# Performance work log

Measured on AMD Instinct MI355X. Metric: run time of the kernel, lower is better.

Reference implementation:

```python
"""Hybrid decoder residual block: parallel Mamba-2 SSD mixer and differential attention, merged by per-channel sigmoid gates (Griffin-style), followed by a SwiGLU FFN. Sandwich RMSNorm around both sub-layers.

Inputs:
  x          (BATCH, SEQ, D_MODEL) float32 residual stream
  positions  (BATCH, SEQ) int32 absolute token positions (used by partial rotary)
  per-layer parameters stacked on a leading DEPTH axis
Output:
  (BATCH, SEQ, D_MODEL) float32
"""
import math
import jax, jax.numpy as jnp
from jax import lax

D_MODEL = 1024
BATCH = 8
SEQ = 2048
DEPTH = 1

SSM_EXPAND = 2
SSM_D_INNER = SSM_EXPAND * D_MODEL
SSM_HEAD_DIM = 64
SSM_N_HEADS = SSM_D_INNER // SSM_HEAD_DIM
SSM_N_GROUPS = 4
SSM_HEADS_PER_GROUP = SSM_N_HEADS // SSM_N_GROUPS
SSM_D_STATE = 128
SSM_CONV = 4
SSM_CHUNK = 128
SSM_CONV_DIM = SSM_D_INNER + 2 * SSM_N_GROUPS * SSM_D_STATE

ATT_HEAD_DIM = 64
ATT_N_HEADS = D_MODEL // (2 * ATT_HEAD_DIM)
ATT_V_DIM = 2 * ATT_HEAD_DIM
ATT_Q_BLOCK = 128
ROPE_THETA = 500000.0
ROPE_DIM = ATT_HEAD_DIM // 4

FFN_HIDDEN = ((8 * D_MODEL + 3 * 256 - 1) // (3 * 256)) * 256

RMS_EPS = 1e-6

Z_END = SSM_D_INNER
XBC_END = Z_END + SSM_CONV_DIM
DT_END = XBC_END + SSM_N_HEADS
Q_END = DT_END + 2 * ATT_N_HEADS * ATT_HEAD_DIM
K_END = Q_END + 2 * ATT_N_HEADS * ATT_HEAD_DIM
V_END = K_END + ATT_N_HEADS * ATT_V_DIM
IN_COLS = V_END + 2 * D_MODEL


def rmsnorm(x, w):
    xf = x.astype(jnp.float32)
    y = xf * lax.rsqrt(jnp.mean(xf * xf, axis=-1, keepdims=True) + RMS_EPS)
    return (y * w.astype(jnp.float32)).astype(x.dtype)


def rope_partial(x, positions):
    half = ROPE_DIM // 2
    inv_freq = ROPE_THETA ** (-jnp.arange(0, ROPE_DIM, 2, dtype=jnp.float32) / ROPE_DIM)
    ang = positions.astype(jnp.float32)[..., None] * inv_freq
    cos = jnp.cos(ang)[:, :, None, :]
    sin = jnp.sin(ang)[:, :, None, :]
    x1 = x[..., :half].astype(jnp.float32)
    x2 = x[..., half:ROPE_DIM].astype(jnp.float32)
    rot = jnp.concatenate([x1 * cos - x2 * sin, x2 * cos + x1 * sin], axis=-1)
    return jnp.concatenate([rot.astype(x.dtype), x[..., ROPE_DIM:]], axis=-1)


def causal_depthwise_conv(u, w, b):
    out = lax.conv_general_dilated(
        u, w[:, None, :].astype(u.dtype), window_strides=(1,), padding=[(SSM_CONV - 1, 0)],
        dimension_numbers=("NWC", "WIO", "NWC"), feature_group_count=u.shape[-1])
    return out + b


def ssd_chunked(xh, dt, A, Bm, Cm):
    b, S = xh.shape[0], xh.shape[1]
    nc = S // SSM_CHUNK
    G, R, P, N = SSM_N_GROUPS, SSM_HEADS_PER_GROUP, SSM_HEAD_DIM, SSM_D_STATE
    xdt = (xh * dt[..., None]).reshape(b, nc, SSM_CHUNK, G, R, P)
    dA = (dt * A).reshape(b, nc, SSM_CHUNK, G, R)
    Bc = Bm.reshape(b, nc, SSM_CHUNK, G, N)
    Cc = Cm.reshape(b, nc, SSM_CHUNK, G, N)
    a_cs = jnp.cumsum(dA, axis=2)
    causal = jnp.tril(jnp.ones((SSM_CHUNK, SSM_CHUNK), dtype=bool))
    seg = a_cs[:, :, :, None] - a_cs[:, :, None, :]
    decay = jnp.exp(jnp.where(causal[None, None, :, :, None, None], seg, -jnp.inf))
    cb = jnp.einsum("bclgn,bcsgn->bclsg", Cc, Bc)
    y_diag = jnp.einsum("bclsg,bclsgr,bcsgrp->bclgrp", cb, decay, xdt)
    decay_to_end = jnp.exp(a_cs[:, :, -1:] - a_cs)
    chunk_states = jnp.einsum("bclgn,bclgr,bclgrp->bcgrpn", Bc, decay_to_end, xdt)
    chunk_decay = jnp.exp(a_cs[:, :, -1])

    def step(h, inp):
        st, dec = inp
        return h * dec[..., None, None] + st, h

    h0 = jnp.zeros((b, G, R, P, N), dtype=chunk_states.dtype)
    _, h_in = lax.scan(step, h0, (jnp.moveaxis(chunk_states, 1, 0), jnp.moveaxis(chunk_decay, 1, 0)))
    h_in = jnp.moveaxis(h_in, 0, 1)
    y_off = jnp.einsum("bclgn,bcgrpn,bclgr->bclgrp", Cc, h_in, jnp.exp(a_cs))
    return (y_diag + y_off).reshape(b, S, SSM_N_HEADS, P)


def mamba2_mixer(z, xbc, dt_raw, conv_w, conv_b, dt_bias, a_log, d_skip, norm_w):
    b, S, _ = z.shape
    xbc = jax.nn.silu(causal_depthwise_conv(xbc, conv_w, conv_b))
    xs, Bm, Cm = jnp.split(xbc, [SSM_D_INNER, SSM_D_INNER + SSM_N_GROUPS * SSM_D_STATE], axis=-1)
    xh = xs.reshape(b, S, SSM_N_HEADS, SSM_HEAD_DIM)
    Bm = Bm.reshape(b, S, SSM_N_GROUPS, SSM_D_STATE)
    Cm = Cm.reshape(b, S, SSM_N_GROUPS, SSM_D_STATE)
    dt = jax.nn.softplus((dt_raw + dt_bias).astype(jnp.float32))
    A = -jnp.exp(a_log.astype(jnp.float32))
    y = ssd_chunked(xh, dt, A, Bm, Cm) + xh * d_skip[:, None]
    y = y.reshape(b, S, SSM_D_INNER) * jax.nn.silu(z)
    g = y.reshape(b, S, SSM_N_GROUPS, SSM_D_INNER // SSM_N_GROUPS).astype(jnp.float32)
    g = g * lax.rsqrt(jnp.mean(g * g, axis=-1, keepdims=True) + RMS_EPS)
    return (g.reshape(b, S, SSM_D_INNER) * norm_w.astype(jnp.float32)).astype(z.dtype)


def diff_attention(q, k, v, positions, lam_q1, lam_k1, lam_q2, lam_k2, subln_w, lam_init):
    b, S, _ = q.shape
    H, d = ATT_N_HEADS, ATT_HEAD_DIM
    q = rope_partial(q.reshape(b, S, 2 * H, d), positions).reshape(b, S, H, 2, d)
    k = rope_partial(k.reshape(b, S, 2 * H, d), positions).reshape(b, S, H, 2, d)
    v = v.reshape(b, S, H, ATT_V_DIM)
    lam = (jnp.exp(jnp.sum(lam_q1.astype(jnp.float32) * lam_k1.astype(jnp.float32)))
           - jnp.exp(jnp.sum(lam_q2.astype(jnp.float32) * lam_k2.astype(jnp.float32))) + lam_init)
    nb = S // ATT_Q_BLOCK
    qb = (q * (d ** -0.5)).reshape(b, nb, ATT_Q_BLOCK, H, 2, d).transpose(1, 0, 2, 3, 4, 5)
    key_pos = jnp.arange(S)

    def block(args):
        qi, i = args
        s = jnp.einsum("bqhmd,bkhmd->bhmqk", qi, k).astype(jnp.float32)
        q_pos = i * ATT_Q_BLOCK + jnp.arange(ATT_Q_BLOCK)
        mask = key_pos[None, :] <= q_pos[:, None]
        p = jax.nn.softmax(jnp.where(mask, s, -jnp.inf), axis=-1)
        w = p[:, :, 0] - lam * p[:, :, 1]
        return jnp.einsum("bhqk,bkhe->bqhe", w.astype(v.dtype), v)

    o = lax.map(block, (qb, jnp.arange(nb)))
    o = o.transpose(1, 0, 2, 3, 4).reshape(b, S, H, ATT_V_DIM)
    o = rmsnorm(o, subln_w) * (1.0 - lam_init)
    return o.reshape(b, S, H * ATT_V_DIM)


def setup_inputs(seed: int = 0) -> dict:
    key = jax.random.key(seed)
    ks = jax.random.split(key, 24)
    f32 = jnp.float32

    def nrm(k, shape, scale):
        return jax.random.normal(k, shape, f32) * scale

    def gain(k, n):
        return 1.0 + 0.02 * jax.random.normal(k, (DEPTH, n), f32)

    x = jax.random.normal(ks[0], (BATCH, SEQ, D_MODEL), f32)
    offsets = jax.random.randint(ks[1], (BATCH, 1), 0, 4096, dtype=jnp.int32)
    positions = jnp.arange(SEQ, dtype=jnp.int32)[None, :] + offsets
    u = jax.random.uniform(ks[5], (DEPTH, SSM_N_HEADS), f32)
    dt0 = jnp.exp(u * (math.log(0.1) - math.log(0.001)) + math.log(0.001))
    dt_bias = dt0 + jnp.log(-jnp.expm1(-dt0))
    a_log = jnp.log(jax.random.uniform(ks[6], (DEPTH, SSM_N_HEADS), f32, 1.0, 16.0))
    return {
        "x": x,
        "positions": positions,
        "w_in": nrm(ks[2], (DEPTH, D_MODEL, IN_COLS), D_MODEL ** -0.5),
        "conv_w": nrm(ks[3], (DEPTH, SSM_CONV, SSM_CONV_DIM), SSM_CONV ** -0.5),
        "conv_b": nrm(ks[4], (DEPTH, SSM_CONV_DIM), 0.02),
        "dt_bias": dt_bias,
        "a_log": a_log,
        "d_skip": 1.0 + 0.02 * jax.random.normal(ks[7], (DEPTH, SSM_N_HEADS), f32),
        "ssm_norm_w": gain(ks[8], SSM_D_INNER),
        "w_ssm_out": nrm(ks[9], (DEPTH, SSM_D_INNER, D_MODEL), SSM_D_INNER ** -0.5),
        "lam_q1": nrm(ks[10], (DEPTH, ATT_HEAD_DIM), 0.1),
        "lam_k1": nrm(ks[11], (DEPTH, ATT_HEAD_DIM), 0.1),
        "lam_q2": nrm(ks[12], (DEPTH, ATT_HEAD_DIM), 0.1),
        "lam_k2": nrm(ks[13], (DEPTH, ATT_HEAD_DIM), 0.1),
        "attn_subln_w": gain(ks[14], ATT_V_DIM),
        "w_attn_out": nrm(ks[15], (DEPTH, ATT_N_HEADS * ATT_V_DIM, D_MODEL), (ATT_N_HEADS * ATT_V_DIM) ** -0.5),
        "w_mix_out": nrm(ks[16], (DEPTH, D_MODEL, D_MODEL), D_MODEL ** -0.5),
        "norm_pre_mix": gain(ks[17], D_MODEL),
        "norm_post_mix": gain(ks[18], D_MODEL),
        "norm_pre_ffn": gain(ks[19], D_MODEL),
        "norm_post_ffn": gain(ks[20], D_MODEL),
        "w_ffn_gate": nrm(ks[21], (DEPTH, D_MODEL, FFN_HIDDEN), D_MODEL ** -0.5),
        "w_ffn_up": nrm(ks[22], (DEPTH, D_MODEL, FFN_HIDDEN), D_MODEL ** -0.5),
        "w_ffn_down": nrm(ks[23], (DEPTH, FFN_HIDDEN, D_MODEL), FFN_HIDDEN ** -0.5),
    }


def reference(x, positions, w_in, conv_w, conv_b, dt_bias, a_log, d_skip, ssm_norm_w, w_ssm_out,
              lam_q1, lam_k1, lam_q2, lam_k2, attn_subln_w, w_attn_out, w_mix_out,
              norm_pre_mix, norm_post_mix, norm_pre_ffn, norm_post_ffn,
              w_ffn_gate, w_ffn_up, w_ffn_down):
    for l in range(DEPTH):
        lam_init = 0.8 - 0.6 * math.exp(-0.3 * l)
        h = rmsnorm(x, norm_pre_mix[l])
        proj = h @ w_in[l]
        z, xbc, dt_raw, q, k, v, gate_logits = jnp.split(
            proj, [Z_END, XBC_END, DT_END, Q_END, K_END, V_END], axis=-1)
        y_ssm = mamba2_mixer(z, xbc, dt_raw, conv_w[l], conv_b[l], dt_bias[l], a_log[l],
                             d_skip[l], ssm_norm_w[l]) @ w_ssm_out[l]
        y_att = diff_attention(q, k, v, positions, lam_q1[l], lam_k1[l], lam_q2[l], lam_k2[l],
                               attn_subln_w[l], lam_init) @ w_attn_out[l]
        gates = jax.nn.sigmoid(gate_logits.astype(jnp.float32)).astype(x.dtype)
        g_ssm, g_att = jnp.split(gates, 2, axis=-1)
        mixed = (g_ssm * y_ssm + g_att * y_att) @ w_mix_out[l]
        x = x + rmsnorm(mixed, norm_post_mix[l])
        h = rmsnorm(x, norm_pre_ffn[l])
        f = (jax.nn.silu(h @ w_ffn_gate[l]) * (h @ w_ffn_up[l])) @ w_ffn_down[l]
        x = x + rmsnorm(f, norm_post_ffn[l])
    return x
```

## Files before the change

kernel.hip:

```cpp
#include <hip/hip_runtime.h>
#include <hip/hip_cooperative_groups.h>
#include <cstdio>
#include <cstdint>
namespace cg = cooperative_groups;

#define LAS __attribute__((address_space(3)))
typedef unsigned short bf16_t;
typedef short bf16x8 __attribute__((ext_vector_type(8)));
typedef short s16x4 __attribute__((ext_vector_type(4)));
typedef float f32x4 __attribute__((ext_vector_type(4)));
typedef float f32x16 __attribute__((ext_vector_type(16)));
typedef unsigned u32x4 __attribute__((ext_vector_type(4)));
typedef unsigned u32x2 __attribute__((ext_vector_type(2)));
typedef float f32x2_t __attribute__((ext_vector_type(2)));
typedef __bf16 bf16x2_t __attribute__((ext_vector_type(2)));
#define DI __device__ __forceinline__

DI int otid() { int t = threadIdx.x; asm volatile("" : "+v"(t)); return t; }
DI int oone() { int t = 1; asm volatile("" : "+s"(t)); return t; }
DI unsigned cvtpk(float lo, float hi) { f32x2_t v = {lo, hi}; bf16x2_t b = __builtin_convertvector(v, bf16x2_t); return __builtin_bit_cast(unsigned, b); }
DI float bflo(unsigned w) { return __uint_as_float(w << 16); }
DI float bfhi(unsigned w) { return __uint_as_float(w & 0xffff0000u); }
DI float silu_f(float x) { return x / (1.f + __expf(-x)); }
DI float sigmoid_f(float x) { return 1.f / (1.f + __expf(-x)); }

constexpr int T_TOK = 16384, SEQ = 2048, DM = 1024, NB = 8;
constexpr int NHS = 32, DIN = 2048, XBCW = 3072, FFH = 2816;
constexpr int N1A = 5376, N1B = 5120, NIN = N1A + N1B;
constexpr float EPS = 1e-6f;
constexpr float QSCALE = 0.125f * 1.4426950408889634f;
constexpr float LAM_INIT = 0.2f;

constexpr size_t MiB = 1u << 20;
constexpr size_t WS_ZY = 0, WS_R96 = 64 * MiB, WS_XN = 160 * MiB, WS_WIN = 192 * MiB, WS_WSSM = 213 * MiB, WS_WATT = 217 * MiB, WS_WMIX = 219 * MiB,
                 WS_WGU = 221 * MiB, WS_WDN = 232 * MiB, WS_DT = 238 * MiB, WS_ROPE = 240 * MiB, WS_BAR = 241 * MiB, WS_END = 242 * MiB;
constexpr int LDS_BYTES = 147456;

struct Params {
    const float* x; const int* pos; const float* w_in; const float* conv_w; const float* conv_b; const float* dt_bias; const float* a_log; const float* d_skip;
    const float* ssm_norm_w; const float* w_ssm_out; const float* lq1; const float* lk1; const float* lq2; const float* lk2; const float* subln_w; const float* w_attn_out;
    const float* w_mix; const float* n_pre_mix; const float* n_post_mix; const float* n_pre_ffn; const float* n_post_ffn; const float* w_gate; const float* w_up; const float* w_down;
    float* out; unsigned char* ws;
};

namespace pg8 {
#define PG8_LAS __attribute__((address_space(3)))
constexpr int BM = 256, BK = 64, HALF = 128, HTB = HALF * BK * 2, STAGE_BYTES = 8 * HTB, NXCD = 8, WGM = 8;
__host__ __device__ __forceinline__ int lds_byte(int r, int c) { const int st = (r >> 4) * 2 + (c >> 5), rr = r & 15, cc = c & 31, ob = rr * 64 + cc * 2; return st * 1024 + (ob ^ (((ob >> 9) & 1) << 5)); }
__host__ __device__ __forceinline__ void stage_rc(int b, int& R, int& C) { const int st = b / 1024, sb = b % 1024, swz = sb ^ (((sb >> 9) & 1) << 5); R = (st >> 1) * 16 + swz / 64; C = (st & 1) * 32 + (swz % 64) / 2; }
__host__ __device__ __forceinline__ int perm32(int rho) { const int n = rho >> 4, i = rho & 15; return 8 * (i >> 2) + 4 * n + (i & 3); }
struct Unit { int pm, pn; };
struct Gemm { const bf16_t* A; const bf16_t* Bt; int M, N, K, lda; };
struct StaticOrder {
    int nM, nN, nwg, G, c;
    __host__ __device__ void init(int M, int N, int G_, int c_) { nM = M / BM; nN = N / BM; nwg = nM * nN; G = G_; c = c_; }
    __host__ __device__ bool next(int i, Unit& u) const {
        const long L = (long)i * G + c; if (L >= nwg) return false;
        int wgid = (int)L; { const int q = nwg / NXCD, r = nwg % NXCD, xcd = wgid % NXCD, off = wgid / NXCD; wgid = (xcd < r ? xcd * (q + 1) : r * (q + 1) + (xcd - r) * q) + off; }
        const int nig = WGM * nN, gid = wgid / nig, fm = gid * WGM, gsz = (nM - fm) < WGM ? (nM - fm) : WGM;
        u.pm = fm + ((wgid % nig) % gsz); u.pn = (wgid % nig) / gsz; return true;
    }
};
template <class Epi, class Sched, bool ALIGN_EPI, bool SP2>
__device__ __forceinline__ void gemm_phase(PG8_LAS unsigned char* lds, const Gemm g, const Sched& S, const Epi& E) {
    const int tid = otid(), wid = __builtin_amdgcn_readfirstlane(tid >> 6), lane = tid & 63, wr = wid >> 2, wc = wid & 3, fr = lane & 15, fq = lane >> 4;
    const int K = g.K, nt = K / BK, lda = g.lda;
    unsigned voffA[2], voffB[2];
#pragma unroll
    for (int i = 0; i < 2; ++i) { int R, C; stage_rc(tid * 16 + i * 8192, R, C); const int Rb = Epi::PERM ? ((R & ~31) + perm32(R & 31)) : R;
        voffA[i] = (unsigned)(R * lda + C) * 2u; voffB[i] = (unsigned)(Rb * K + C) * 2u; }
    const size_t kstep = (size_t)(BK * 2);
    const size_t hstepA = (size_t)HALF * lda * 2, hstepB = (size_t)HALF * K * 2;
    const size_t tstepA = 2 * hstepA, tstepB = 2 * hstepB;
    const unsigned ldsw = (unsigned)wid * 1024u;
    const int aoff = lds_byte(wr * 64 + fr, fq * 8), boff = lds_byte(wc * 32 + fr, fq * 8);
#define PG8_SA(b, h) (((b) * 2 + (h)) * HTB)
#define PG8_SB(b, h) ((4 + (b) * 2 + (h)) * HTB)
#define PG8_STAGE(bufoff, gbase, voff) do { _Pragma("unroll") for (int _i = 0; _i < 2; ++_i) \
        __builtin_amdgcn_global_load_lds((const unsigned*)((const char*)(gbase) + (voff)[_i]), (PG8_LAS unsigned*)(lds + (bufoff) + ldsw + _i * 8192), 16, 0, 0); } while (0)
#define PG8_LDA(dst, b, h) do { _Pragma("unroll") for (int m = 0; m < 4; ++m) _Pragma("unroll") for (int k = 0; k < 2; ++k) dst[m][k] = *(const PG8_LAS bf16x8*)(lds + PG8_SA(b, h) + aoff + m * 2048 + k * 1024); } while (0)
#define PG8_LDB(dst, b, h) do { _Pragma("unroll") for (int n = 0; n < 2; ++n) _Pragma("unroll") for (int k = 0; k < 2; ++k) dst[n][k] = *(const PG8_LAS bf16x8*)(lds + PG8_SB(b, h) + boff + n * 2048 + k * 1024); } while (0)
// ... 224 lines not shown
    for (int j = 0; j < 4; ++j) { v[j] = xr[64 * j]; s += (v[j].x * v[j].x + v[j].y * v[j].y) + (v[j].z * v[j].z + v[j].w * v[j].w); }
    const float rstd = rsqrtf(wave_sum(s) * (1.f / DM) + EPS);
    u32x2* o8 = (u32x2*)orow + lane;
#pragma unroll
    for (int j = 0; j < 4; ++j) { const f32x4 g = wr_[64 * j]; u32x2 o; o.x = cvtpk(v[j].x * rstd * g.x, v[j].y * rstd * g.y); o.y = cvtpk(v[j].z * rstd * g.z, v[j].w * rstd * g.w); o8[64 * j] = o; }
}

DI void p0_prologue(const Params& P, LAS unsigned char* lds, int G) {
    const int tid = otid(), lane = tid & 63, wave = tid >> 6;
    LAS float* scr = (LAS float*)(lds + wave * 16384);
    const int gw = blockIdx.x * 8 + wave, NGW = G * 8;
    unsigned char* ws = P.ws;
    bf16_t* Win = (bf16_t*)(ws + WS_WIN); bf16_t* Wssm = (bf16_t*)(ws + WS_WSSM); bf16_t* Watt = (bf16_t*)(ws + WS_WATT); bf16_t* Wmix = (bf16_t*)(ws + WS_WMIX);
    bf16_t* Wgu = (bf16_t*)(ws + WS_WGU); bf16_t* Wdn = (bf16_t*)(ws + WS_WDN);
    constexpr int INC = 10272;
    constexpr int I_IN = 16 * 320, I_DT = 16, I_SSM = 32 * 32, I_ATT = 16 * 32, I_MIX = 16 * 32, I_G = 16 * 88, I_U = 16 * 88, I_D = 44 * 32;
    constexpr int NIT = I_IN + I_DT + I_SSM + I_ATT + I_MIX + I_G + I_U + I_D;
    for (int it = gw; it < NIT; it += NGW) {
        int r = it;
        if (r < I_IN) { const int kb = r / 320, nb = r % 320; const int n0 = nb * 32;
            const int src = n0 < 5120 ? n0 : n0 + 32; const int dst = n0 < 5120 ? n0 : n0 + 256;
            transpose_item(P.w_in, INC, src, kb * 64, Win, DM, dst, nullptr, scr, lane); continue; } r -= I_IN;
        if (r < I_DT) { transpose_item(P.w_in, INC, 5120, r * 64, Win, DM, 5120, nullptr, scr, lane); continue; } r -= I_DT;
        if (r < I_SSM) { const int kb = r / 32, nb = r % 32; transpose_item(P.w_ssm_out, DM, nb * 32, kb * 64, Wssm, DIN, nb * 32, P.ssm_norm_w, scr, lane); continue; } r -= I_SSM;
        if (r < I_ATT) { const int kb = r / 32, nb = r % 32; transpose_item(P.w_attn_out, DM, nb * 32, kb * 64, Watt, DM, nb * 32, nullptr, scr, lane); continue; } r -= I_ATT;
        if (r < I_MIX) { const int kb = r / 32, nb = r % 32; transpose_item(P.w_mix, DM, nb * 32, kb * 64, Wmix, DM, nb * 32, nullptr, scr, lane); continue; } r -= I_MIX;
        if (r < I_G) { const int kb = r / 88, nb = r % 88; const int n0 = nb * 32; transpose_item(P.w_gate, FFH, n0, kb * 64, Wgu, DM, 256 * (n0 >> 7) + (n0 & 127), nullptr, scr, lane); continue; } r -= I_G;
        if (r < I_U) { const int kb = r / 88, nb = r % 88; const int n0 = nb * 32; transpose_item(P.w_up, FFH, n0, kb * 64, Wgu, DM, 256 * (n0 >> 7) + 128 + (n0 & 127), nullptr, scr, lane); continue; } r -= I_U;
        { const int kb = r / 32, nb = r % 32; transpose_item(P.w_down, DM, nb * 32, kb * 64, Wdn, FFH, nb * 32, nullptr, scr, lane); }
    }
    bf16_t* XN = (bf16_t*)(ws + WS_XN);
    for (int m = gw; m < T_TOK; m += NGW) rms_row_to_bf16(P.x + (size_t)m * DM, P.n_pre_mix, XN + (size_t)m * DM, lane);
    float* ROPE = (float*)(ws + WS_ROPE);
    for (int e = blockIdx.x * 512 + tid; e < T_TOK * 8; e += G * 512) {
        const int t = e >> 3, i = e & 7;
        const float invf = i == 0 ? 1.0f : i == 1 ? 0.1939227432012558f : i == 2 ? 0.03760603070259094f : i == 3 ? 0.007292664609849453f : i == 4 ? 0.0014142135623842478f
                          : i == 5 ? 0.00027424818836152554f : i == 6 ? 5.318296098266728e-05f : 1.0313386155758053e-05f;
        const float ang = (float)P.pos[t] * invf;
        const double a = (double)ang; const double k = rint(a * 0.15915494309189535); const double rr = a - k * 6.283185307179586;
        const float rf = (float)rr;
        ROPE[t * 16 + i] = __cosf(rf); ROPE[t * 16 + 8 + i] = __sinf(rf);
    }
}

DI s16x4 trrd(const LAS unsigned char* p) { return __builtin_bit_cast(s16x4, __builtin_amdgcn_ds_read_tr16_b64_v4i16((LAS s16x4*)p)); }
DI bf16x8 cat8(s16x4 lo, s16x4 hi) { return __builtin_shufflevector(lo, hi, 0, 1, 2, 3, 4, 5, 6, 7); }
#define MFMA32(a, b, c) __builtin_amdgcn_mfma_f32_32x32x16_bf16((a), (b), (c), 0, 0, 0)
DI int crow(int i, int hi) { return (i & 3) + 8 * (i >> 2) + 4 * hi; }

constexpr int SS_BC = 272, SS_X = 144;
constexpr int L_CS = 0, L_BS = L_CS + 128 * SS_BC, L_HS = L_BS + 128 * SS_BC, L_XS = L_HS + 64 * SS_BC, L_XW = L_XS + 128 * SS_X, L_DT = L_XW + 128 * SS_X, L_DA = L_DT + 512, L_ACS = L_DA + 512, L_SSD_END = L_ACS + 512;
static_assert(L_SSD_END <= 131072, "ssd lds");

template <int R> DI void conv_rows(const bf16_t* XBC, int t0, int r0, bool first, int col, const float* conv_w, const float* conv_b, float (&outv)[R][8]) {
    u32x4 in[R + 3];
#pragma unroll
    for (int i = 0; i < R + 3; ++i) { const int rr = r0 - 3 + i; if (first && rr < 0) in[i] = (u32x4){0u, 0u, 0u, 0u}; else in[i] = *(const u32x4*)(XBC + (size_t)(t0 + rr) * XBCW + col); }
    float w[4][8], bsv[8];
#pragma unroll
    for (int j = 0; j < 4; ++j) { const f32x4 a = *(const f32x4*)(conv_w + j * XBCW + col), b = *(const f32x4*)(conv_w + j * XBCW + col + 4);
        w[j][0] = a.x; w[j][1] = a.y; w[j][2] = a.z; w[j][3] = a.w; w[j][4] = b.x; w[j][5] = b.y; w[j][6] = b.z; w[j][7] = b.w; }
    { const f32x4 a = *(const f32x4*)(conv_b + col), b = *(const f32x4*)(conv_b + col + 4); bsv[0] = a.x; bsv[1] = a.y; bsv[2] = a.z; bsv[3] = a.w; bsv[4] = b.x; bsv[5] = b.y; bsv[6] = b.z; bsv[7] = b.w; }
#pragma unroll
    for (int r = 0; r < R; ++r) {
#pragma unroll
        for (int c = 0; c < 8; ++c) outv[r][c] = bsv[c];
#pragma unroll
        for (int j = 0; j < 4; ++j) { const u32x4 v = in[r + j];
            outv[r][0] += w[j][0] * bflo(v.x); outv[r][1] += w[j][1] * bfhi(v.x); outv[r][2] += w[j][2] * bflo(v.y); outv[r][3] += w[j][3] * bfhi(v.y);
            outv[r][4] += w[j][4] * bflo(v.z); outv[r][5] += w[j][5] * bfhi(v.z); outv[r][6] += w[j][6] * bflo(v.w); outv[r][7] += w[j][7] * bfhi(v.w); }
#pragma unroll
        for (int c = 0; c < 8; ++c) outv[r][c] = silu_f(outv[r][c]);
    }
}

DI void ssd_unit(const Params& P, LAS unsigned char* lds, int b, int h, bool dostore = true) {
    const int tid = otid(), lane = tid & 63, wid = __builtin_amdgcn_readfirstlane(tid >> 6), r32 = lane & 31, hi = lane >> 5;
    const int q4 = (lane & 15) >> 2, p4 = lane & 3, g1 = (lane >> 4) & 1;
    const int g = h >> 3;
    bf16_t* ZY = (bf16_t*)(P.ws + WS_ZY); const bf16_t* XBC = (const bf16_t*)(P.ws + WS_R96); const float* DT = (const float*)(P.ws + WS_DT);
    const float Ah = -__expf(P.a_log[h]), Dh = P.d_skip[h];
    LAS float* sm_dt = (LAS float*)(lds + L_DT); LAS float* sm_da = (LAS float*)(lds + L_DA); LAS float* sm_acs = (LAS float*)(lds + L_ACS);
    const int pb = wid & 1, lb = wid >> 1;
    f32x16 hacc;
#pragma unroll
    for (int i = 0; i < 16; ++i) hacc[i] = 0.f;
    for (int c = 0; c < 16; ++c) {
        const int t0 = b * SEQ + c * 128; const bool first = (c == 0);
        if (tid < 128) { const float dtv = DT[(size_t)(t0 + tid) * NHS + h]; sm_dt[tid] = dtv; sm_da[tid] = dtv * Ah; }
        __syncthreads();
        if (tid < 128) { float s = 0.f; for (int i = 0; i <= tid; ++i) s += sm_da[i]; sm_acs[tid] = s; }
        __syncthreads();
        const float a_end = sm_acs[127];
        { const int cgp = tid & 31, rs = tid >> 5; const bool isB = cgp < 16; const int col = DIN + (isB ? 0 : 512) + g * 128 + (cgp & 15) * 8; const int r0 = rs * 8;
            float ov[8][8]; conv_rows<8>(XBC, t0, r0, first, col, P.conv_w, P.conv_b, ov);
            LAS unsigned char* dst = lds + (isB ? L_BS : L_CS) + (cgp & 15) * 16;
#pragma unroll
            for (int r = 0; r < 8; ++r) { u32x4 w; w.x = cvtpk(ov[r][0], ov[r][1]); w.y = cvtpk(ov[r][2], ov[r][3]); w.z = cvtpk(ov[r][4], ov[r][5]); w.w = cvtpk(ov[r][6], ov[r][7]);
                *(LAS u32x4*)(dst + (r0 + r) * SS_BC) = w; } }
        { const int cgx = tid & 7, rs = tid >> 3; const int col = h * 64 + cgx * 8; const int r0 = rs * 2;
            float ov[2][8]; conv_rows<2>(XBC, t0, r0, first, col, P.conv_w, P.conv_b, ov);
#pragma unroll
            for (int r = 0; r < 2; ++r) { const int l = r0 + r; const float wl = sm_dt[l] * __expf(a_end - sm_acs[l]);
                u32x4 w; w.x = cvtpk(ov[r][0], ov[r][1]); w.y = cvtpk(ov[r][2], ov[r][3]); w.z = cvtpk(ov[r][4], ov[r][5]); w.w = cvtpk(ov[r][6], ov[r][7]);
                *(LAS u32x4*)(lds + L_XS + l * SS_X + cgx * 16) = w;
                w.x = cvtpk(ov[r][0] * wl, ov[r][1] * wl); w.y = cvtpk(ov[r][2] * wl, ov[r][3] * wl); w.z = cvtpk(ov[r][4] * wl, ov[r][5] * wl); w.w = cvtpk(ov[r][6] * wl, ov[r][7] * wl);
                *(LAS u32x4*)(lds + L_XW + l * SS_X + cgx * 16) = w; } }
        {
#pragma unroll
            for (int i = 0; i < 16; ++i) { const int p = 32 * pb + crow(i, hi), n = 32 * lb + r32; *(LAS bf16_t*)(lds + L_HS + p * SS_BC + n * 2) = (bf16_t)(cvtpk(hacc[i], 0.f) & 0xffffu); } }
        __syncthreads();
        bf16x8 cf[8];
#pragma unroll
        for (int ks = 0; ks < 8; ++ks) cf[ks] = *(const LAS bf16x8*)(lds + L_CS + (32 * lb + r32) * SS_BC + (16 * ks + 8 * hi) * 2);
        f32x16 acc;
#pragma unroll
        for (int i = 0; i < 16; ++i) acc[i] = 0.f;
#pragma unroll
        for (int ks = 0; ks < 8; ++ks) { const bf16x8 a = *(const LAS bf16x8*)(lds + L_HS + (32 * pb + r32) * SS_BC + (16 * ks + 8 * hi) * 2); acc = MFMA32(a, cf[ks], acc); }
        const float acs_l = sm_acs[32 * lb + r32];
        { const float ea = __expf(acs_l);
#pragma unroll
          for (int i = 0; i < 16; ++i) acc[i] *= ea; }
        for (int sb = 0; sb <= lb; ++sb) {
            f32x16 st;
#pragma unroll
            for (int i = 0; i < 16; ++i) st[i] = 0.f;
#pragma unroll
            for (int ks = 0; ks < 8; ++ks) { const bf16x8 a = *(const LAS bf16x8*)(lds + L_BS + (32 * sb + r32) * SS_BC + (16 * ks + 8 * hi) * 2); st = MFMA32(a, cf[ks], st); }
            const int l = 32 * lb + r32;
#pragma unroll
            for (int i = 0; i < 16; ++i) { const int s = 32 * sb + crow(i, hi); float v = st[i] * __expf(acs_l - sm_acs[s]) * sm_dt[s]; v = (s <= l) ? v : 0.f; if (s == l) v += Dh; st[i] = v; }
#pragma unroll
            for (int k2 = 0; k2 < 2; ++k2) {
                u32x4 mw; mw.x = cvtpk(st[8 * k2 + 0], st[8 * k2 + 1]); mw.y = cvtpk(st[8 * k2 + 2], st[8 * k2 + 3]); mw.z = cvtpk(st[8 * k2 + 4], st[8 * k2 + 5]); mw.w = cvtpk(st[8 * k2 + 6], st[8 * k2 + 7]);
                const LAS unsigned char* xp = lds + L_XS + (32 * sb + 16 * k2 + 4 * hi + q4) * SS_X + (32 * pb + 16 * g1) * 2 + 8 * p4;
                const bf16x8 a = cat8(trrd(xp), trrd(xp + 8 * SS_X));
                acc = MFMA32(a, __builtin_bit_cast(bf16x8, mw), acc);
            }
        }
        {
            const size_t trow = (size_t)(t0 + 32 * lb + r32) * DIN + h * 64 + 32 * pb + 4 * hi;
#pragma unroll
            for (int g4 = 0; g4 < 4; ++g4) { bf16_t* zp = ZY + trow + 8 * g4; const u32x2 zw = *(const u32x2*)zp;
                u32x2 o; o.x = cvtpk(acc[4 * g4 + 0] * bflo(zw.x), acc[4 * g4 + 1] * bfhi(zw.x)); o.y = cvtpk(acc[4 * g4 + 2] * bflo(zw.y), acc[4 * g4 + 3] * bfhi(zw.y));
                if (dostore) *(u32x2*)zp = o; }
        }
        { const float ee = __expf(a_end);
#pragma unroll
          for (int i = 0; i < 16; ++i) hacc[i] *= ee; }
#pragma unroll
        for (int ks = 0; ks < 8; ++ks) {
            const LAS unsigned char* xp = lds + L_XW + (16 * ks + 8 * hi + q4) * SS_X + (32 * pb + 16 * g1) * 2 + 8 * p4;
            const LAS unsigned char* bp = lds + L_BS + (16 * ks + 8 * hi + q4) * SS_BC + (32 * lb + 16 * g1) * 2 + 8 * p4;
            const bf16x8 a = cat8(trrd(xp), trrd(xp + 4 * SS_X));
            const bf16x8 bb = cat8(trrd(bp), trrd(bp + 4 * SS_BC));
            hacc = MFMA32(a, bb, hacc);
        }
        __syncthreads();
    }
}

constexpr int AT_KS = 144, AT_VS = 288;
constexpr int LA_K = 0, LA_V = LA_K + 2 * 64 * AT_KS, LA_ST = LA_V + 2 * 64 * AT_VS, LA_END = LA_ST + 8 * 32 * 64 * 4;
static_assert(LA_END <= 131072 - 64, "attn lds");

DI void attn_unit(const Params& P, LAS unsigned char* lds, int b, int hh, int qb, float lam, bool dostore = true) {
    const int tid = otid(), lane = tid & 63, wid = __builtin_amdgcn_readfirstlane(tid >> 6), r32 = lane & 31, hi = lane >> 5;
    const int q4 = (lane & 15) >> 2, p4 = lane & 3, g1 = (lane >> 4) & 1;
    bf16_t* QKV = (bf16_t*)(P.ws + WS_R96);
    const size_t rowbase = (size_t)b * SEQ; const int q0 = qb * 256;
    const int qmin_w = q0 + wid * 32;
    const int ntile = (q0 + 256) / 64;
    LAS unsigned* stash = (LAS unsigned*)(lds + LA_ST) + wid * 2048 + lane;
    const int krow_ = tid >> 3, kch = tid & 7, vrow = tid >> 4, vch = tid & 15;
    for (int sub = 0; sub < 2; ++sub) {
        const bf16_t* Kg = QKV + rowbase * XBCW + DM + hh * 128 + sub * 64 + kch * 8;
        const bf16_t* Vg = QKV + rowbase * XBCW + 2 * DM + hh * 128 + vch * 8;
        bf16x8 qf[4];
        { const bf16_t* Qg = QKV + (rowbase + qmin_w + r32) * XBCW + hh * 128 + sub * 64 + hi * 8;
#pragma unroll
          for (int d0 = 0; d0 < 4; ++d0) qf[d0] = *(const bf16x8*)(Qg + d0 * 16); }
        float mrun = -1e30f, lrun = 0.f;
        f32x16 o[4];
#pragma unroll
        for (int e = 0; e < 4; ++e)
#pragma unroll
            for (int i = 0; i < 16; ++i) o[e][i] = 0.f;
        u32x4 kreg, vreg0, vreg1;
        kreg = *(const u32x4*)(Kg + (size_t)krow_ * XBCW); vreg0 = *(const u32x4*)(Vg + (size_t)vrow * XBCW); vreg1 = *(const u32x4*)(Vg + (size_t)(vrow + 32) * XBCW);
        for (int j = 0; j < ntile; ++j) {
            LAS unsigned char* Ks = lds + LA_K + (j & 1) * 64 * AT_KS; LAS unsigned char* Vs = lds + LA_V + (j & 1) * 64 * AT_VS;
            *(LAS u32x4*)(Ks + krow_ * AT_KS + kch * 16) = kreg;
            *(LAS u32x4*)(Vs + vrow * AT_VS + vch * 16) = vreg0; *(LAS u32x4*)(Vs + (vrow + 32) * AT_VS + vch * 16) = vreg1;
            __syncthreads();
            if (j + 1 < ntile) { const size_t ro = (size_t)(j + 1) * 64;
                kreg = *(const u32x4*)(Kg + (ro + krow_) * XBCW); vreg0 = *(const u32x4*)(Vg + (ro + vrow) * XBCW); vreg1 = *(const u32x4*)(Vg + (ro + vrow + 32) * XBCW); }
            if (64 * j <= qmin_w + 31) {
                f32x16 s0, s1;
#pragma unroll
                for (int i = 0; i < 16; ++i) { s0[i] = 0.f; s1[i] = 0.f; }
#pragma unroll
                for (int d0 = 0; d0 < 4; ++d0) {
                    const bf16x8 a0 = *(const LAS bf16x8*)(Ks + r32 * AT_KS + (d0 * 16 + hi * 8) * 2);
                    const bf16x8 a1 = *(const LAS bf16x8*)(Ks + (32 + r32) * AT_KS + (d0 * 16 + hi * 8) * 2);
                    s0 = MFMA32(a0, qf[d0], s0); s1 = MFMA32(a1, qf[d0], s1);
                }
                if (64 * j + 63 > qmin_w) {
                    const int qg = qmin_w + r32;
#pragma unroll
                    for (int i = 0; i < 16; ++i) { const int kv = 64 * j + crow(i, hi); if (kv > qg) s0[i] = -INFINITY; if (kv + 32 > qg) s1[i] = -INFINITY; }
                }
                float mx = s0[0];
// ... 141 lines not shown
        unsigned nloc = b.st[0], nx = b.st[1];
        if (nloc == 0u) { xcd_barrier_complete(bar, b.x, nloc, nx); b.st[0] = nloc; b.st[1] = nx; }
        const unsigned old = xb_add(&bar[XB_XSUB(b.x)], 1u);
        const unsigned gen = old / nloc;
        if (old + 1u == (gen + 1u) * nloc) {
            __builtin_amdgcn_fence(__ATOMIC_RELEASE, "agent");
            asm volatile("s_waitcnt vmcnt(0)" ::: "memory");
            const unsigned og = xb_add(&bar[XB_TOP], 1u);
            const unsigned tg = og / nx;
            if (og + 1u == (tg + 1u) * nx) xb_add(&bar[XB_TOPGEN], 1u);
            else XB_SPIN(xb_ld(&bar[XB_TOPGEN]) == tg, bar);
            __builtin_amdgcn_fence(__ATOMIC_ACQUIRE, "agent");
            xb_add(&bar[XB_XGEN(b.x)], 1u);
            asm volatile("s_waitcnt vmcnt(0)" ::: "memory");
        } else {
            XB_SPIN(xb_ld(&bar[XB_XGEN(b.x)]) == gen, bar);
            __builtin_amdgcn_fence(__ATOMIC_ACQUIRE, "agent");
            asm volatile("s_waitcnt vmcnt(0)" ::: "memory");
        }
    }
    __syncthreads();
}

__global__ void __launch_bounds__(512, 2) hybrid_fwd(Params P) {
    extern __shared__ __attribute__((aligned(16))) unsigned char lds_raw[];
    LAS unsigned char* lds = (LAS unsigned char*)lds_raw;
    cg::grid_group grid = cg::this_grid();
    const int G = gridDim.x, NGW = G * 8;
#define PHASE_IDS const int tid = otid(), lane = tid & 63, wave = tid >> 6, gw = blockIdx.x * 8 + wave; (void)tid; (void)lane; (void)wave; (void)gw
    unsigned char* ws = P.ws;
    bf16_t* ZY = (bf16_t*)(ws + WS_ZY); bf16_t* R96 = (bf16_t*)(ws + WS_R96); bf16_t* XN = (bf16_t*)(ws + WS_XN);
    const bf16_t* Win = (const bf16_t*)(ws + WS_WIN); const bf16_t* Wssm = (const bf16_t*)(ws + WS_WSSM); const bf16_t* Watt = (const bf16_t*)(ws + WS_WATT);
    const bf16_t* Wmix = (const bf16_t*)(ws + WS_WMIX); const bf16_t* Wgu = (const bf16_t*)(ws + WS_WGU); const bf16_t* Wdn = (const bf16_t*)(ws + WS_WDN);
    float* DT = (float*)(ws + WS_DT); const float* ROPE = (const float*)(ws + WS_ROPE);
    bf16_t* GATES = (bf16_t*)P.out;
    float* F32 = (float*)(ws + WS_ZY);

    p0_prologue(P, lds, G);
#ifdef PROBE_P0
    __syncthreads(); p0_prologue(P, lds, G);
#endif
    { unsigned* bw = (unsigned*)(ws + WS_BAR); if (blockIdx.x == 0) for (int i = otid(); i < XCD_BAR_WORDS; i += 512) bw[i] = 0u;
      if (otid() < 2) ((volatile LAS unsigned*)(lds + 131072 + 64))[otid()] = 0u; }
    grid.sync();
    const XcdBarrier xbar = xcd_barrier_post((unsigned*)(ws + WS_BAR), (volatile LAS unsigned*)(lds + 131072 + 64));
#define GRID_BAR() xcd_barrier(xbar)
#ifdef PROBE_SYNC
    for (int i = 0; i < 10; ++i) GRID_BAR();
#endif
    { pg8::Gemm g{XN, Win, T_TOK, N1A, DM, DM}; pg8::StaticOrder S; S.init(T_TOK, N1A, G, (int)blockIdx.x);
      EpiP1a E{ZY, R96, DT, P.dt_bias};
      pg8::gemm_phase<EpiP1a, pg8::StaticOrder, true, true>(lds, g, S, E); }
    GRID_BAR();
#ifdef PROBE_SSD
    { const int one = oone(); for (int rep = 0; rep < 2; ++rep) for (int u = blockIdx.x; u < NB * NHS; u += G) ssd_unit(P, lds, u >> 5, u & 31, rep == one); }
#else
    for (int u = blockIdx.x; u < NB * NHS; u += G) ssd_unit(P, lds, u >> 5, u & 31);
#endif
    GRID_BAR();
    { pg8::Gemm g{XN, Win + (size_t)N1A * DM, T_TOK, N1B, DM, DM}; pg8::StaticOrder S; S.init(T_TOK, N1B, G, (int)blockIdx.x);
      EpiP1b E{R96, GATES, ROPE};
      pg8::gemm_phase<EpiP1b, pg8::StaticOrder, true, true>(lds, g, S, E); }
    GRID_BAR();
    {
        PHASE_IDS;
        LAS float* lamp = (LAS float*)(lds + 131072);
        if (wave == 0) { const float a = wave_sum(P.lq1[lane] * P.lk1[lane]), c = wave_sum(P.lq2[lane] * P.lk2[lane]); if (lane == 0) lamp[0] = expf(a) - expf(c) + LAM_INIT; }
        __syncthreads();
        const float lam = lamp[0];
#ifdef PROBE_ATT
        { const int one = oone(); for (int rep = 0; rep < 2; ++rep) for (int it = blockIdx.x; it < 256; it += G) {
            const int bh = it >> 2, s = it & 3;
            attn_unit(P, lds, bh >> 3, bh & 7, 7 - s, lam, rep == one);
            attn_unit(P, lds, bh >> 3, bh & 7, s, lam, rep == one);
        } }
#else
        for (int it = blockIdx.x; it < 256; it += G) {
            const int bh = it >> 2, s = it & 3;
            attn_unit(P, lds, bh >> 3, bh & 7, 7 - s, lam);
            attn_unit(P, lds, bh >> 3, bh & 7, s, lam);
        }
#endif
        for (int m = gw; m < T_TOK; m += NGW) ynorm_row(ZY + (size_t)m * DIN, lane);
    }
    GRID_BAR();
    { bf16_t* MIXIN = XN;
      { pg8::Gemm g{ZY, Wssm, T_TOK, DM, DIN, DIN}; pg8::StaticOrder S; S.init(T_TOK, DM, G, (int)blockIdx.x); EpiSsmOut E{MIXIN, GATES};
        pg8::gemm_phase<EpiSsmOut, pg8::StaticOrder, true, true>(lds, g, S, E); }
      { pg8::Gemm g{R96, Watt, T_TOK, DM, DM, XBCW}; pg8::StaticOrder S; S.init(T_TOK, DM, G, (int)blockIdx.x); EpiAttOut E{MIXIN, GATES};
        pg8::gemm_phase<EpiAttOut, pg8::StaticOrder, true, true>(lds, g, S, E); } }
    GRID_BAR();
    { pg8::Gemm g{XN, Wmix, T_TOK, DM, DM, DM}; pg8::StaticOrder S; S.init(T_TOK, DM, G, (int)blockIdx.x); EpiF32 E{F32};
      pg8::gemm_phase<EpiF32, pg8::StaticOrder, true, true>(lds, g, S, E); }
    GRID_BAR();
    { PHASE_IDS;
    for (int m = gw; m < T_TOK; m += NGW) row_pass5(F32 + (size_t)m * DM, P.x + (size_t)m * DM, P.n_post_mix, P.n_pre_ffn, P.out + (size_t)m * DM, XN + (size_t)m * DM, lane); }
    GRID_BAR();
    { pg8::Gemm g{XN, Wgu, T_TOK, 2 * FFH, DM, DM}; pg8::StaticOrder S; S.init(T_TOK, 2 * FFH, G, (int)blockIdx.x); EpiSwiglu E{R96};
      pg8::gemm_phase<EpiSwiglu, pg8::StaticOrder, true, true>(lds, g, S, E); }
    GRID_BAR();
    { pg8::Gemm g{R96, Wdn, T_TOK, DM, FFH, FFH}; pg8::StaticOrder S; S.init(T_TOK, DM, G, (int)blockIdx.x); EpiF32 E{F32};
      pg8::gemm_phase<EpiF32, pg8::StaticOrder, true, true>(lds, g, S, E); }
    GRID_BAR();
    { PHASE_IDS;
    for (int m = gw; m < T_TOK; m += NGW) row_pass8(F32 + (size_t)m * DM, P.n_post_ffn, P.out + (size_t)m * DM, lane); }
}

extern "C" void kernel_launch(void* const* d_in, const int* in_sizes, int n_in, void* d_out, int out_size, void* d_ws, size_t ws_size, hipStream_t stream) {
    static int grid = 0;
    if (grid == 0) {
        if (n_in != 24 || out_size != T_TOK * DM || ws_size < WS_END) { fprintf(stderr, "kernel_launch: unexpected shapes (n_in %d out %d ws %zu)\n", n_in, out_size, ws_size); grid = -1; return; }
        int dev = 0, cus = 0, per_cu = 0;
        hipGetDevice(&dev); hipDeviceGetAttribute(&cus, hipDeviceAttributeMultiprocessorCount, dev);
// ... 19 lines not shown
```

Baseline: 1.507 ms.

## Precompute B/C conv in a prepass, move dt GEMM out, prefetch SSD chunk inputs

Shrinks the first input-projection GEMM so it no longer computes the dt columns, and adds a grid-wide prepass phase. That phase computes the causal conv+SiLU for the B/C channels once per token into a scratch buffer (the output tensor) and computes dt with a small MFMA loop plus softplus. The SSD unit now loads precomputed B/C, prefetches the next chunk's inputs into registers during the current chunk, and replaces the serial per-thread prefix sum with a wave shuffle scan. This removes B/C conv work that was repeated for every head in a group and hides load latency, at the cost of an extra grid barrier, an extra pass over memory, and more registers.

```diff
diff --git a/kernel.hip b/kernel.hip
--- a/kernel.hip
+++ b/kernel.hip
@@ -26,7 +26,7 @@
 
 constexpr int T_TOK = 16384, SEQ = 2048, DM = 1024, NB = 8;
 constexpr int NHS = 32, DIN = 2048, XBCW = 3072, FFH = 2816;
-constexpr int N1A = 5376, N1B = 5120, NIN = N1A + N1B;
+constexpr int N1A = 5120, N1B = 5120, N1B_ROW0 = 5376;
 constexpr float EPS = 1e-6f;
 constexpr float QSCALE = 0.125f * 1.4426950408889634f;
 constexpr float LAM_INIT = 0.2f;
@@ -357,10 +357,11 @@
 constexpr int L_CS = 0, L_BS = L_CS + 128 * SS_BC, L_HS = L_BS + 128 * SS_BC, L_XS = L_HS + 64 * SS_BC, L_XW = L_XS + 128 * SS_X, L_DT = L_XW + 128 * SS_X, L_DA = L_DT + 512, L_ACS = L_DA + 512, L_SSD_END = L_ACS + 512;
 static_assert(L_SSD_END <= 131072, "ssd lds");
 
-template <int R> DI void conv_rows(const bf16_t* XBC, int t0, int r0, bool first, int col, const float* conv_w, const float* conv_b, float (&outv)[R][8]) {
-    u32x4 in[R + 3];
+template <int R> DI void conv_load(const bf16_t* XBC, int t0, int r0, bool first, int col, u32x4 (&in)[R + 3]) {
 #pragma unroll
     for (int i = 0; i < R + 3; ++i) { const int rr = r0 - 3 + i; if (first && rr < 0) in[i] = (u32x4){0u, 0u, 0u, 0u}; else in[i] = *(const u32x4*)(XBC + (size_t)(t0 + rr) * XBCW + col); }
+}
+template <int R> DI void conv_apply(const u32x4 (&in)[R + 3], int col, const float* conv_w, const float* conv_b, float (&outv)[R][8]) {
     float w[4][8], bsv[8];
 #pragma unroll
     for (int j = 0; j < 4; ++j) { const f32x4 a = *(const f32x4*)(conv_w + j * XBCW + col), b = *(const f32x4*)(conv_w + j * XBCW + col + 4);
@@ -376,6 +377,34 @@
             outv[r][4] += w[j][4] * bflo(v.z); outv[r][5] += w[j][5] * bfhi(v.z); outv[r][6] += w[j][6] * bflo(v.w); outv[r][7] += w[j][7] * bfhi(v.w); }
 #pragma unroll
         for (int c = 0; c < 8; ++c) outv[r][c] = silu_f(outv[r][c]);
+    }
+}
+
+DI void p1c_prepass(const Params& P, int G) {
+    const int tid = otid(), lane = tid & 63, wave = tid >> 6, r32 = lane & 31, hi = lane >> 5;
+    const bf16_t* XBC = (const bf16_t*)(P.ws + WS_R96); bf16_t* BCc = (bf16_t*)P.out;
+    for (int it = blockIdx.x * 512 + tid; it < (T_TOK / 8) * 128; it += G * 512) {
+        const int cg8 = it & 127, seg = it >> 7; const int t0 = seg * 8; const bool first = (t0 & (SEQ - 1)) == 0;
+        const int col = DIN + cg8 * 8;
+        u32x4 in[11]; conv_load<8>(XBC, t0, 0, first, col, in);
+        float ov[8][8]; conv_apply<8>(in, col, P.conv_w, P.conv_b, ov);
+#pragma unroll
+        for (int r = 0; r < 8; ++r) { u32x4 w; w.x = cvtpk(ov[r][0], ov[r][1]); w.y = cvtpk(ov[r][2], ov[r][3]); w.z = cvtpk(ov[r][4], ov[r][5]); w.w = cvtpk(ov[r][6], ov[r][7]);
+            *(u32x4*)(BCc + (size_t)(t0 + r) * 1024 + cg8 * 8) = w; }
+    }
+    const int gw = blockIdx.x * 8 + wave;
+    if ((gw & 3) == 0 && (gw >> 2) < T_TOK / 32) {
+        const int rb = gw >> 2;
+        const bf16_t* ap = (const bf16_t*)(P.ws + WS_XN) + (size_t)(32 * rb + r32) * DM + 8 * hi;
+        const bf16_t* bp = (const bf16_t*)(P.ws + WS_WIN) + (size_t)(5120 + r32) * DM + 8 * hi;
+        f32x16 acc;
+#pragma unroll
+        for (int i = 0; i < 16; ++i) acc[i] = 0.f;
+#pragma unroll 8
+        for (int ks = 0; ks < 64; ++ks) { const bf16x8 a = *(const bf16x8*)(ap + 16 * ks), bb = *(const bf16x8*)(bp + 16 * ks); acc = MFMA32(a, bb, acc); }
+        float* DT = (float*)(P.ws + WS_DT); const float bias = P.dt_bias[r32];
+#pragma unroll
+        for (int i = 0; i < 16; ++i) { float v = acc[i] + bias; v = v > 20.f ? v : log1pf(__expf(v)); DT[(size_t)(32 * rb + crow(i, hi)) * NHS + r32] = v; }
     }
 }
 
@@ -383,37 +412,45 @@
     const int tid = otid(), lane = tid & 63, wid = __builtin_amdgcn_readfirstlane(tid >> 6), r32 = lane & 31, hi = lane >> 5;
     const int q4 = (lane & 15) >> 2, p4 = lane & 3, g1 = (lane >> 4) & 1;
     const int g = h >> 3;
-    bf16_t* ZY = (bf16_t*)(P.ws + WS_ZY); const bf16_t* XBC = (const bf16_t*)(P.ws + WS_R96); const float* DT = (const float*)(P.ws + WS_DT);
+    bf16_t* ZY = (bf16_t*)(P.ws + WS_ZY); const bf16_t* XBC = (const bf16_t*)(P.ws + WS_R96); const float* DT = (const float*)(P.ws + WS_DT); const bf16_t* BCc = (const bf16_t*)P.out;
     const float Ah = -__expf(P.a_log[h]), Dh = P.d_skip[h];
-    LAS float* sm_dt = (LAS float*)(lds + L_DT); LAS float* sm_da = (LAS float*)(lds + L_DA); LAS float* sm_acs = (LAS float*)(lds + L_ACS);
+    LAS float* sm_dt = (LAS float*)(lds + L_DT); LAS float* sm_acs = (LAS float*)(lds + L_ACS);
     const int pb = wid & 1, lb = wid >> 1;
     f32x16 hacc;
 #pragma unroll
     for (int i = 0; i < 16; ++i) hacc[i] = 0.f;
+    const int bcch = tid & 31, bcrow = tid >> 5;
+    const bf16_t* bcsrc = BCc + (size_t)(b * SEQ + bcrow) * 1024 + (bcch < 16 ? g * 128 + bcch * 8 : 512 + g * 128 + (bcch - 16) * 8);
+    LAS unsigned char* bcdst = lds + (bcch < 16 ? L_BS : L_CS) + bcrow * SS_BC + (bcch & 15) * 16;
+    const int cgx = tid & 7, xr0 = (tid >> 3) * 2, xcol = h * 64 + cgx * 8;
+    u32x4 bcr[8], xin[5]; float dt0 = 0.f, dt1 = 0.f;
+#define SSD_PREFETCH(cc) do { const int t0n = b * SEQ + (cc) * 128; \
+        _Pragma("unroll") for (int j = 0; j < 8; ++j) bcr[j] = *(const u32x4*)(bcsrc + (size_t)((cc) * 128 + 16 * j) * 1024); \
+        conv_load<2>(XBC, t0n, xr0, (cc) == 0, xcol, xin); \
+        if (wid == 0) { dt0 = DT[(size_t)(t0n + 2 * lane) * NHS + h]; dt1 = DT[(size_t)(t0n + 2 * lane + 1) * NHS + h]; } } while (0)
+    SSD_PREFETCH(0);
     for (int c = 0; c < 16; ++c) {
-        const int t0 = b * SEQ + c * 128; const bool first = (c == 0);
-        if (tid < 128) { const float dtv = DT[(size_t)(t0 + tid) * NHS + h]; sm_dt[tid] = dtv; sm_da[tid] = dtv * Ah; }
-        __syncthreads();
-        if (tid < 128) { float s = 0.f; for (int i = 0; i <= tid; ++i) s += sm_da[i]; sm_acs[tid] = s; }
+        const int t0 = b * SEQ + c * 128;
+        if (wid == 0) {
+            const float e0 = dt0 * Ah, e1 = dt1 * Ah; float sc = e0 + e1;
+#pragma unroll
+            for (int d = 1; d < 64; d <<= 1) { const float t = __shfl_up(sc, d); if (lane >= d) sc += t; }
+            sm_dt[2 * lane] = dt0; sm_dt[2 * lane + 1] = dt1; sm_acs[2 * lane] = sc - e1; sm_acs[2 * lane + 1] = sc;
+        }
+#pragma unroll
+        for (int j = 0; j < 8; ++j) *(LAS u32x4*)(bcdst + 16 * j * SS_BC) = bcr[j];
+#pragma unroll
+        for (int i = 0; i < 16; ++i) { const int p = 32 * pb + crow(i, hi), n = 32 * lb + r32; *(LAS bf16_t*)(lds + L_HS + p * SS_BC + n * 2) = (bf16_t)(cvtpk(hacc[i], 0.f) & 0xffffu); }
         __syncthreads();
         const float a_end = sm_acs[127];
-        { const int cgp = tid & 31, rs = tid >> 5; const bool isB = cgp < 16; const int col = DIN + (isB ? 0 : 512) + g * 128 + (cgp & 15) * 8; const int r0 = rs * 8;
-            float ov[8][8]; conv_rows<8>(XBC, t0, r0, first, col, P.conv_w, P.conv_b, ov);
-            LAS unsigned char* dst = lds + (isB ? L_BS : L_CS) + (cgp & 15) * 16;
-#pragma unroll
-            for (int r = 0; r < 8; ++r) { u32x4 w; w.x = cvtpk(ov[r][0], ov[r][1]); w.y = cvtpk(ov[r][2], ov[r][3]); w.z = cvtpk(ov[r][4], ov[r][5]); w.w = cvtpk(ov[r][6], ov[r][7]);
-                *(LAS u32x4*)(dst + (r0 + r) * SS_BC) = w; } }
-        { const int cgx = tid & 7, rs = tid >> 3; const int col = h * 64 + cgx * 8; const int r0 = rs * 2;
-            float ov[2][8]; conv_rows<2>(XBC, t0, r0, first, col, P.conv_w, P.conv_b, ov);
-#pragma unroll
-            for (int r = 0; r < 2; ++r) { const int l = r0 + r; const float wl = sm_dt[l] * __expf(a_end - sm_acs[l]);
+        { float ov[2][8]; conv_apply<2>(xin, xcol, P.conv_w, P.conv_b, ov);
+#pragma unroll
+            for (int r = 0; r < 2; ++r) { const int l = xr0 + r; const float wl = sm_dt[l] * __expf(a_end - sm_acs[l]);
                 u32x4 w; w.x = cvtpk(ov[r][0], ov[r][1]); w.y = cvtpk(ov[r][2], ov[r][3]); w.z = cvtpk(ov[r][4], ov[r][5]); w.w = cvtpk(ov[r][6], ov[r][7]);
                 *(LAS u32x4*)(lds + L_XS + l * SS_X + cgx * 16) = w;
                 w.x = cvtpk(ov[r][0] * wl, ov[r][1] * wl); w.y = cvtpk(ov[r][2] * wl, ov[r][3] * wl); w.z = cvtpk(ov[r][4] * wl, ov[r][5] * wl); w.w = cvtpk(ov[r][6] * wl, ov[r][7] * wl);
                 *(LAS u32x4*)(lds + L_XW + l * SS_X + cgx * 16) = w; } }
-        {
-#pragma unroll
-            for (int i = 0; i < 16; ++i) { const int p = 32 * pb + crow(i, hi), n = 32 * lb + r32; *(LAS bf16_t*)(lds + L_HS + p * SS_BC + n * 2) = (bf16_t)(cvtpk(hacc[i], 0.f) & 0xffffu); } }
+        if (c + 1 < 16) SSD_PREFETCH(c + 1);
         __syncthreads();
         bf16x8 cf[8];
 #pragma unroll
@@ -464,6 +501,7 @@
         }
         __syncthreads();
     }
+#undef SSD_PREFETCH
 }
 
 constexpr int AT_KS = 144, AT_VS = 288;
@@ -711,13 +749,15 @@
       EpiP1a E{ZY, R96, DT, P.dt_bias};
       pg8::gemm_phase<EpiP1a, pg8::StaticOrder, true, true>(lds, g, S, E); }
     GRID_BAR();
+    p1c_prepass(P, G);
+    GRID_BAR();
 #ifdef PROBE_SSD
     { const int one = oone(); for (int rep = 0; rep < 2; ++rep) for (int u = blockIdx.x; u < NB * NHS; u += G) ssd_unit(P, lds, u >> 5, u & 31, rep == one); }
 #else
     for (int u = blockIdx.x; u < NB * NHS; u += G) ssd_unit(P, lds, u >> 5, u & 31);
 #endif
     GRID_BAR();
-    { pg8::Gemm g{XN, Win + (size_t)N1A * DM, T_TOK, N1B, DM, DM}; pg8::StaticOrder S; S.init(T_TOK, N1B, G, (int)blockIdx.x);
+    { pg8::Gemm g{XN, Win + (size_t)N1B_ROW0 * DM, T_TOK, N1B, DM, DM}; pg8::StaticOrder S; S.init(T_TOK, N1B, G, (int)blockIdx.x);
       EpiP1b E{R96, GATES, ROPE};
       pg8::gemm_phase<EpiP1b, pg8::StaticOrder, true, true>(lds, g, S, E); }
     GRID_BAR();
```

After: 1.321 ms. 12.4% less time.
